# Performance work log

Hardware: AMD Instinct MI355X
Metric: run time of the kernel (lower is better)

The kernel has to match this reference:

```python
"""Hybrid parallel-branch backbone for a flow-matching generator over latent tokens.

Runs DEPTH layers of one trunk. Each layer is a single adaLN-modulated mixer sub-layer.
Three softmax token mixers run in parallel on the same normalised input:
  A: grouped-query attention with per-head QK RMS-norm and 2-D axial rotary positions,
  B: multi-head latent attention (low-rank compressed KV, decoupled 2-D rotary key),
  C: differential attention (difference of two softmax maps, learned lambda, per-head subln).
Each branch output is multiplied by its own SiLU gate path, projected to D_MODEL,
merged by per-channel sigmoid gates, and passed through one output projection.
Context tokens are an un-noised prefix that shares all layer weights, is modulated by
c_ctx, and reads only context keys; latent queries read all context keys plus all
latent keys in one softmax.

Inputs:  x (BATCH, SEQ, D_MODEL), c (BATCH, D_MODEL), ctx (BATCH, CTX_LEN, D_MODEL),
         c_ctx (D_MODEL,), per-layer parameters stacked on a leading DEPTH axis.
Output:  latent stream (BATCH, SEQ, D_MODEL).
"""
import math
import jax
import jax.numpy as jnp
from jax import lax
import numpy as np

D_MODEL = 2048
BATCH = 4
SEQ = 4096
DEPTH = 4

GRID_W = 64
CTX_LEN = 256
Q_BLOCK = 128
ROPE_THETA = 10000.0
EPS = 1e-6

HEAD_DIM = 128
BRANCH_WIDTH = 1024
N_BRANCHES = 3
GQA_HEADS = 8
GQA_KV_HEADS = 2
GQA_GROUP = GQA_HEADS // GQA_KV_HEADS
MLA_HEADS = 8
MLA_NOPE = 128
MLA_ROPE = 64
MLA_V = 128
MLA_KV_RANK = 512
DIFF_HEADS = 8
DIFF_QK = 64
DIFF_V = 128

IN_SIZES = (
    GQA_HEADS * HEAD_DIM,
    GQA_KV_HEADS * HEAD_DIM,
    GQA_KV_HEADS * HEAD_DIM,
    MLA_HEADS * (MLA_NOPE + MLA_ROPE),
    MLA_KV_RANK,
    MLA_ROPE,
    DIFF_HEADS * 2 * DIFF_QK,
    DIFF_HEADS * 2 * DIFF_QK,
    DIFF_HEADS * DIFF_V,
    N_BRANCHES * BRANCH_WIDTH,
    N_BRANCHES * D_MODEL,
)
IN_COLS = sum(IN_SIZES)


def rms_norm(x, w):
    x32 = x.astype(jnp.float32)
    y = x32 * lax.rsqrt(jnp.mean(jnp.square(x32), axis=-1, keepdims=True) + EPS)
    return (y * w.astype(jnp.float32)).astype(x.dtype)


def axial_rope_tables(pos_row, pos_col, rot_dim):
    axis_dim = rot_dim // 2
    inv_freq = ROPE_THETA ** (-jnp.arange(0, axis_dim, 2, dtype=jnp.float32) / axis_dim)
    ang_r = pos_row[:, None] * inv_freq
    ang_c = pos_col[:, None] * inv_freq
    ang = jnp.concatenate([ang_r, ang_r, ang_c, ang_c], axis=-1)
    return jnp.cos(ang), jnp.sin(ang)


def rotate_half(x):
    x1, x2 = jnp.split(x, 2, axis=-1)
    return jnp.concatenate([-x2, x1], axis=-1)


def apply_axial_rope(x, tab):
    cos, sin = tab
    shape = (cos.shape[0],) + (1,) * (x.ndim - 3) + (cos.shape[1],)
    cos = cos.reshape(shape).astype(x.dtype)
    sin = sin.reshape(shape).astype(x.dtype)
    xr, xc = jnp.split(x, 2, axis=-1)
    rot = jnp.concatenate([rotate_half(xr), rotate_half(xc)], axis=-1)
    return x * cos + rot * sin


def attn_probs(q, k):
    s = jnp.einsum('bqhgd,bkhd->bhgqk', q.astype(jnp.float32), k.astype(jnp.float32))
    return jax.nn.softmax(s * (q.shape[-1] ** -0.5), axis=-1)


def attn_apply(p, v):
    return jnp.einsum('bhgqk,bkhd->bqhgd', p.astype(v.dtype), v)


def sweep_query_blocks(fn, qs):
    b, n = qs[0].shape[:2]
    nblk = n // Q_BLOCK
    to_blocks = lambda a: jnp.moveaxis(a.reshape((b, nblk, Q_BLOCK) + a.shape[2:]), 1, 0)
    from_blocks = lambda a: jnp.moveaxis(a, 0, 1).reshape((b, n) + a.shape[3:])
    out = lax.map(fn, tuple(to_blocks(q) for q in qs))
    return jax.tree_util.tree_map(from_blocks, out)


def stream_qkv(h, p, tabs):
    b, n, _ = h.shape
    splits = [int(i) for i in np.cumsum(IN_SIZES)[:-1]]
    (gq, gk, gv, mq, mckv, mkr, dq, dk, dv, gate_in, merge_in) = jnp.split(h @ p['w_in'], splits, axis=-1)
    gq = rms_norm(gq.reshape(b, n, GQA_KV_HEADS, GQA_GROUP, HEAD_DIM), p['gqa_q_norm'])
    gk = rms_norm(gk.reshape(b, n, GQA_KV_HEADS, HEAD_DIM), p['gqa_k_norm'])
    gv = gv.reshape(b, n, GQA_KV_HEADS, HEAD_DIM)
    mq = mq.reshape(b, n, MLA_HEADS, 1, MLA_NOPE + MLA_ROPE)
    mq_nope = rms_norm(mq[..., :MLA_NOPE], p['mla_q_nope_norm'])
    mq_rope = rms_norm(mq[..., MLA_NOPE:], p['mla_q_rope_norm'])
    c_kv = rms_norm(mckv, p['mla_kv_norm'])
    mk_nope = rms_norm((c_kv @ p['mla_w_uk']).reshape(b, n, MLA_HEADS, MLA_NOPE), p['mla_k_nope_norm'])
    mv = (c_kv @ p['mla_w_uv']).reshape(b, n, MLA_HEADS, MLA_V)
    mk_rope = rms_norm(mkr, p['mla_k_rope_norm'])[:, :, None, :]
    dq = rms_norm(dq.reshape(b, n, DIFF_HEADS, 2, DIFF_QK), p['diff_q_norm'])
    dk = rms_norm(dk.reshape(b, n, DIFF_HEADS, 2, DIFF_QK), p['diff_k_norm'])
    dv = dv.reshape(b, n, DIFF_HEADS, DIFF_V)
    if tabs is not None:
        gq = apply_axial_rope(gq, tabs[HEAD_DIM])
        gk = apply_axial_rope(gk, tabs[HEAD_DIM])
        mq_rope = apply_axial_rope(mq_rope, tabs[MLA_ROPE])
        mk_rope = apply_axial_rope(mk_rope, tabs[MLA_ROPE])
        dq = apply_axial_rope(dq, tabs[DIFF_QK])
        dk = apply_axial_rope(dk, tabs[DIFF_QK])
    mq = jnp.concatenate([mq_nope, mq_rope], axis=-1)
    mk = jnp.concatenate([mk_nope, jnp.broadcast_to(mk_rope, (b, n, MLA_HEADS, MLA_ROPE))], axis=-1)
    queries = (gq, mq, dq[:, :, :, 0:1, :], dq[:, :, :, 1:2, :])
    kv = (gk, gv, mk, mv, dk[:, :, :, 0, :], dk[:, :, :, 1, :], dv)
    return queries, kv, gate_in, merge_in


def attend_all(queries, kv, lam):
    gq, mq, dq1, dq2 = queries
    gk, gv, mk, mv, dk1, dk2, dv = kv
    o_a = attn_apply(attn_probs(gq, gk), gv)
    o_b = attn_apply(attn_probs(mq, mk), mv)
    o_c = attn_apply(attn_probs(dq1, dk1) - lam * attn_probs(dq2, dk2), dv)
    return o_a, o_b, o_c


def merge_branches(outs, gate_in, merge_in, p, lam_init):
    o_a, o_b, o_c = outs
    b, n = gate_in.shape[:2]
    o_c = rms_norm(o_c.reshape(b, n, DIFF_HEADS, DIFF_V), p['diff_subln']) * (1.0 - lam_init)
    branches = (o_a.reshape(b, n, BRANCH_WIDTH), o_b.reshape(b, n, BRANCH_WIDTH), o_c.reshape(b, n, BRANCH_WIDTH))
    g = jnp.split(jax.nn.silu(gate_in), N_BRANCHES, axis=-1)
    m = jnp.split(jax.nn.sigmoid(merge_in + p['b_merge']), N_BRANCHES, axis=-1)
    y = (m[0] * ((branches[0] * g[0]) @ p['w_br_gqa'])
         + m[1] * ((branches[1] * g[1]) @ p['w_br_mla'])
         + m[2] * ((branches[2] * g[2]) @ p['w_br_diff']))
    return y @ p['w_out']


def setup_inputs(seed: int = 0) -> dict:
    key = jax.random.key(seed)
    ks = jax.random.split(key, 32)
    counter = iter(range(32))

    def nrm(shape, scale):
        return jax.random.normal(ks[next(counter)], shape, jnp.float32) * scale

    def gain(dim):
        return 1.0 + nrm((DEPTH, dim), 0.02)

    L = DEPTH
    return {
        'x': nrm((BATCH, SEQ, D_MODEL), 1.0),
        'c': nrm((BATCH, D_MODEL), 1.0),
        'ctx': nrm((BATCH, CTX_LEN, D_MODEL), 1.0),
        'c_ctx': nrm((D_MODEL,), 1.0),
        'norm_w': gain(D_MODEL),
        'w_ada': nrm((L, D_MODEL, 3 * D_MODEL), 0.5 * D_MODEL ** -0.5),
        'b_ada': nrm((L, 3 * D_MODEL), 0.01),
        'w_in': nrm((L, D_MODEL, IN_COLS), D_MODEL ** -0.5),
        'b_merge': nrm((L, N_BRANCHES * D_MODEL), 0.01),
        'gqa_q_norm': gain(HEAD_DIM),
        'gqa_k_norm': gain(HEAD_DIM),
        'mla_q_nope_norm': gain(MLA_NOPE),
        'mla_q_rope_norm': gain(MLA_ROPE),
        'mla_kv_norm': gain(MLA_KV_RANK),
        'mla_w_uk': nrm((L, MLA_KV_RANK, MLA_HEADS * MLA_NOPE), MLA_KV_RANK ** -0.5),
        'mla_w_uv': nrm((L, MLA_KV_RANK, MLA_HEADS * MLA_V), MLA_KV_RANK ** -0.5),
        'mla_k_nope_norm': gain(MLA_NOPE),
        'mla_k_rope_norm': gain(MLA_ROPE),
        'diff_q_norm': gain(DIFF_QK),
        'diff_k_norm': gain(DIFF_QK),
        'diff_lambda_q1': nrm((L, DIFF_QK), 0.1),
        'diff_lambda_k1': nrm((L, DIFF_QK), 0.1),
        'diff_lambda_q2': nrm((L, DIFF_QK), 0.1),
        'diff_lambda_k2': nrm((L, DIFF_QK), 0.1),
        'diff_subln': gain(DIFF_V),
        'w_br_gqa': nrm((L, BRANCH_WIDTH, D_MODEL), BRANCH_WIDTH ** -0.5),
        'w_br_mla': nrm((L, BRANCH_WIDTH, D_MODEL), BRANCH_WIDTH ** -0.5),
        'w_br_diff': nrm((L, BRANCH_WIDTH, D_MODEL), BRANCH_WIDTH ** -0.5),
        'w_out': nrm((L, D_MODEL, D_MODEL), D_MODEL ** -0.5),
    }


def reference(x, c, ctx, c_ctx, norm_w, w_ada, b_ada, w_in, b_merge,
              gqa_q_norm, gqa_k_norm,
              mla_q_nope_norm, mla_q_rope_norm, mla_kv_norm, mla_w_uk, mla_w_uv,
              mla_k_nope_norm, mla_k_rope_norm,
              diff_q_norm, diff_k_norm, diff_lambda_q1, diff_lambda_k1,
              diff_lambda_q2, diff_lambda_k2, diff_subln,
              w_br_gqa, w_br_mla, w_br_diff, w_out):
    n = x.shape[1]
    rows = n // GRID_W
    pos_row = jnp.repeat(jnp.arange(rows, dtype=jnp.float32), GRID_W)
    pos_col = jnp.tile(jnp.arange(GRID_W, dtype=jnp.float32), rows)
    tabs = {d: axial_rope_tables(pos_row, pos_col, d) for d in (HEAD_DIM, MLA_ROPE, DIFF_QK)}

    silu_c = jax.nn.silu(c)
    silu_cc = jax.nn.silu(c_ctx)
    for l in range(DEPTH):
        p = dict(
            w_in=w_in[l], b_merge=b_merge[l],
            gqa_q_norm=gqa_q_norm[l], gqa_k_norm=gqa_k_norm[l],
            mla_q_nope_norm=mla_q_nope_norm[l], mla_q_rope_norm=mla_q_rope_norm[l],
            mla_kv_norm=mla_kv_norm[l], mla_w_uk=mla_w_uk[l], mla_w_uv=mla_w_uv[l],
            mla_k_nope_norm=mla_k_nope_norm[l], mla_k_rope_norm=mla_k_rope_norm[l],
            diff_q_norm=diff_q_norm[l], diff_k_norm=diff_k_norm[l], diff_subln=diff_subln[l],
            w_br_gqa=w_br_gqa[l], w_br_mla=w_br_mla[l], w_br_diff=w_br_diff[l], w_out=w_out[l],
        )
        shift, scale, gate = jnp.split(silu_c @ w_ada[l] + b_ada[l], 3, axis=-1)
        shift_c, scale_c, gate_c = jnp.split(silu_cc @ w_ada[l] + b_ada[l], 3, axis=-1)
        h_lat = rms_norm(x, norm_w[l]) * (1.0 + scale[:, None, :]) + shift[:, None, :]
        h_ctx = rms_norm(ctx, norm_w[l]) * (1.0 + scale_c) + shift_c

        q_lat, kv_lat, gate_lat, merge_lat = stream_qkv(h_lat, p, tabs)
        q_ctx, kv_ctx, gate_ctx, merge_ctx = stream_qkv(h_ctx, p, None)

        lam_init = 0.8 - 0.6 * math.exp(-0.3 * l)
        lam = (jnp.exp(jnp.sum(diff_lambda_q1[l].astype(jnp.float32) * diff_lambda_k1[l].astype(jnp.float32)))
               - jnp.exp(jnp.sum(diff_lambda_q2[l].astype(jnp.float32) * diff_lambda_k2[l].astype(jnp.float32)))
               + lam_init)

        kv_all = tuple(jnp.concatenate([kc, kl], axis=1) for kc, kl in zip(kv_ctx, kv_lat))
        o_lat = sweep_query_blocks(lambda qb: attend_all(qb, kv_all, lam), q_lat)
        out_lat = merge_branches(o_lat, gate_lat, merge_lat, p, lam_init)
        if l < DEPTH - 1:
            o_ctx = attend_all(q_ctx, kv_ctx, lam)
            out_ctx = merge_branches(o_ctx, gate_ctx, merge_ctx, p, lam_init)
            ctx = ctx + gate_c * out_ctx
        x = x + gate[:, None, :] * out_lat
    return x
```

## Files before the change

### kernel.hip

```cpp
#include <hip/hip_runtime.h>
#include <hip/hip_cooperative_groups.h>
#include <cstdio>
#include <cstdint>
namespace cg = cooperative_groups;

#ifndef MK_MASK
#define MK_MASK 127
#endif
#ifndef MK_ATYPE
#define MK_ATYPE 7
#endif
#ifndef MK_G1T
#define MK_G1T 127
#endif
#ifndef ATT_SD_A
#define ATT_SD_A 2
#endif
#ifndef ATT_SD_B
#define ATT_SD_B 1
#endif
#ifndef ATT_SD_C
#define ATT_SD_C 2
#endif
#ifndef ATT_DBL_B
#define ATT_DBL_B true
#endif
#ifndef ATT_DBL
#define ATT_DBL false
#endif
#ifndef QKT_GRP
#define QKT_GRP 0
#endif
#ifndef MK_COOP
#define MK_COOP 1
#endif

#define LAS __attribute__((address_space(3)))
typedef unsigned short bf16_t;
typedef short bf16x8 __attribute__((ext_vector_type(8)));
typedef short s16x4 __attribute__((ext_vector_type(4)));
typedef float f32x4 __attribute__((ext_vector_type(4)));
typedef float f32x16 __attribute__((ext_vector_type(16)));
typedef unsigned u32x4 __attribute__((ext_vector_type(4)));
typedef unsigned u32x2 __attribute__((ext_vector_type(2)));

constexpr int DM = 2048, NBATCH = 4, SEQ = 4096, CTXL = 256, DEPTH = 4;
constexpr int MLAT = NBATCH * SEQ, MCTX = NBATCH * CTXL, MTOT = MLAT + MCTX;
constexpr int INC = 15936, NIN = 16128;
constexpr float EPS = 1e-6f;
#ifndef MK_REP_ST
#define MK_REP_ST -1
#endif
constexpr int PPL = 5;
constexpr int NPH = 1 + PPL * DEPTH;

constexpr size_t alignup(size_t x) { return (x + 255) / 256 * 256; }
constexpr size_t WS_MOD = 0;
constexpr size_t WS_TC64 = WS_MOD + alignup((size_t)DEPTH * 5 * 6144 * 4);
constexpr size_t WS_TS64 = WS_TC64 + 4096, WS_TC128 = WS_TS64 + 4096, WS_TS128 = WS_TC128 + 8192;
constexpr size_t WS_LAM = WS_TS128 + 8192;
constexpr size_t WS_BAR = WS_LAM + 256;
constexpr size_t WS_CNT = WS_BAR + 16384;
constexpr size_t CNT_BYTES = (size_t)DEPTH * 68 * 256;
constexpr size_t WS_WIN = WS_CNT + CNT_BYTES;
constexpr size_t WS_WUP = WS_WIN + (size_t)DEPTH * NIN * DM * 2;
constexpr size_t WS_WBR = WS_WUP + (size_t)DEPTH * 2048 * 512 * 2;
constexpr size_t WS_WOUT = WS_WBR + (size_t)DEPTH * 2048 * 3072 * 2;
constexpr size_t WS_H = WS_WOUT + (size_t)DEPTH * 2048 * 2048 * 2;
constexpr size_t WS_QA = WS_H + (size_t)MTOT * 2048 * 2;
constexpr size_t WS_KA = WS_QA + (size_t)MTOT * 1024 * 2;
constexpr size_t WS_VA = WS_KA + (size_t)MTOT * 256 * 2;
constexpr size_t WS_QB = WS_VA + (size_t)MTOT * 256 * 2;
constexpr size_t WS_KB = WS_QB + (size_t)MTOT * 1536 * 2;
constexpr size_t WS_CKV = WS_KB + (size_t)MTOT * 1536 * 2;
constexpr size_t WS_VB = WS_CKV + (size_t)MTOT * 512 * 2;
constexpr size_t WS_QC = WS_VB + (size_t)MTOT * 1024 * 2;
constexpr size_t WS_KC = WS_QC + (size_t)MTOT * 1024 * 2;
constexpr size_t WS_VC = WS_KC + (size_t)MTOT * 1024 * 2;
constexpr size_t WS_GATE = WS_VC + (size_t)MTOT * 1024 * 2;
constexpr size_t WS_MRG = WS_GATE + (size_t)MTOT * 3072 * 2;
constexpr size_t WS_BR = WS_MRG + (size_t)MTOT * 6144 * 2;
constexpr size_t WS_Y = WS_BR + (size_t)MTOT * 3072 * 2;
constexpr size_t WS_SS = WS_Y + (size_t)MTOT * 2048 * 2;
constexpr size_t WS_CTXW = WS_SS + (size_t)MTOT * 8 * 4;
constexpr size_t WS_SCR = WS_CTXW + (size_t)MCTX * DM * 4;
constexpr size_t WS_END = WS_SCR + (size_t)256 * 64 * 512 * 4;

constexpr int RING_BYTES = 131072, XCH_OFF = RING_BYTES, LDS_BYTES = 147456;

__device__ __forceinline__ float bf2f(unsigned h) { return __uint_as_float(h << 16); }
__device__ __forceinline__ unsigned cvt_pk_bf16(float lo, float hi) { unsigned r; asm volatile("v_cvt_pk_bf16_f32 %0, %1, %2" : "=v"(r) : "v"(lo), "v"(hi)); return r; }
__device__ __forceinline__ float wave_sum(float v) {
#pragma unroll
    for (int o = 1; o < 64; o <<= 1) v += __shfl_xor(v, o);
    return v;
}
__device__ __forceinline__ float sigm_f(float x) { return __builtin_amdgcn_rcpf(1.f + __builtin_amdgcn_exp2f(-1.4426950408889634f * x)); }
__device__ __forceinline__ float silu_f(float x) { return x * sigm_f(x); }
__device__ __forceinline__ unsigned cvt_pk_bf16_safe(float lo, float hi) { unsigned r; asm volatile("s_nop 1\n\tv_cvt_pk_bf16_f32 %0, %1, %2" : "=v"(r) : "v"(lo), "v"(hi)); return r; }
__device__ __forceinline__ void store8_safe(bf16_t* p, f32x4 a, f32x4 b) {
    u32x4 w; w.x = cvt_pk_bf16_safe(a[0], a[1]); w.y = cvt_pk_bf16_safe(a[2], a[3]); w.z = cvt_pk_bf16_safe(b[0], b[1]); w.w = cvt_pk_bf16_safe(b[2], b[3]);
    *(u32x4*)p = w;
}
__device__ __forceinline__ void store8(bf16_t* p, f32x4 a, f32x4 b) {
    u32x4 w; w.x = cvt_pk_bf16(a[0], a[1]); w.y = cvt_pk_bf16(a[2], a[3]); w.z = cvt_pk_bf16(b[0], b[1]); w.w = cvt_pk_bf16(b[2], b[3]);
    *(u32x4*)p = w;
}

namespace pg8 {
constexpr int BM = 256, BK = 64, HALF = 128, HTB = HALF * BK * 2, NXCD = 8, WGM = 8;
__host__ __device__ __forceinline__ int lds_byte(int r, int c) { const int st = (r >> 4) * 2 + (c >> 5), rr = r & 15, cc = c & 31, ob = rr * 64 + cc * 2; return st * 1024 + (ob ^ (((ob >> 9) & 1) << 5)); }
__host__ __device__ __forceinline__ void stage_rc(int b, int& R, int& C) { const int st = b / 1024, sb = b % 1024, swz = sb ^ (((sb >> 9) & 1) << 5); R = (st >> 1) * 16 + swz / 64; C = (st & 1) * 32 + (swz % 64) / 2; }
__host__ __device__ __forceinline__ int perm32(int rho) { const int n = rho >> 4, i = rho & 15; return 8 * (i >> 2) + 4 * n + (i & 3); }

struct Unit { int pm, pn; };
struct Gemm { const bf16_t* A; const bf16_t* Bt; int M, N, K; };
struct StaticOrder {
    int nM, nN, nwg, G, c, fixed, fpm, fpn;
    __device__ void init(int M, int N, int G_, int c_) { nM = M / BM; nN = N / BM; nwg = nM * nN; G = G_; c = c_; fixed = 0; fpm = 0; fpn = 0; }
    __device__ void init_one(int pm, int pn) { nM = 1; nN = 1; nwg = 1; G = 1; c = 0; fixed = 1; fpm = pm; fpn = pn; }
    __device__ bool next(int i, Unit& u) const {
        if (fixed) { if (i > 0) return false; u.pm = fpm; u.pn = fpn; return true; }
        const long L = (long)i * G + c; if (L >= nwg) return false;
        int wgid = (int)L; { const int q = nwg / NXCD, r = nwg % NXCD, xcd = wgid % NXCD, off = wgid / NXCD; wgid = (xcd < r ? xcd * (q + 1) : r * (q + 1) + (xcd - r) * q) + off; }
        const int nig = WGM * nN, gid = wgid / nig, fm = gid * WGM, gsz = (nM - fm) < WGM ? (nM - fm) : WGM;
        u.pm = fm + ((wgid % nig) % gsz); u.pn = (wgid % nig) / gsz; return true;
    }
};

template <class Epi>
__device__ __forceinline__ void gemm_phase(LAS unsigned char* lds, const Gemm g, const StaticOrder& S, const Epi& E, const int tid) {
    const int wid = __builtin_amdgcn_readfirstlane(tid >> 6), lane = tid & 63, wr = wid >> 2, wc = wid & 3, fr = lane & 15, fq = lane >> 4;
    const int K = g.K, nt = K / BK;
    unsigned voffA[2], voffB[2];
#pragma unroll
    for (int i = 0; i < 2; ++i) { int R, C; stage_rc(tid * 16 + i * 8192, R, C); const int Rb = (R & ~31) + perm32(R & 31);
        voffA[i] = (unsigned)(R * K + C) * 2u; voffB[i] = (unsigned)(Rb * K + C) * 2u; }
    const size_t kstep = (size_t)(BK * 2);
    const size_t hstep = (size_t)HALF * K * 2;
    const size_t tstep = 2 * hstep;
    const unsigned ldsw = (unsigned)wid * 1024u;
    const int aoff = lds_byte(wr * 64 + fr, fq * 8), boff = lds_byte(wc * 32 + fr, fq * 8);
#define PG8_SA(b, h) (((b) * 2 + (h)) * HTB)
#define PG8_SB(b, h) ((4 + (b) * 2 + (h)) * HTB)
#define PG8_STAGE(bufoff, gbase, voff) do { _Pragma("unroll") for (int _i = 0; _i < 2; ++_i) \
        __builtin_amdgcn_global_load_lds((const unsigned*)((const char*)(gbase) + (voff)[_i]), (LAS unsigned*)(lds + (bufoff) + ldsw + _i * 8192), 16, 0, 0); } while (0)
#define PG8_LDA(dst, b, h) do { _Pragma("unroll") for (int m = 0; m < 4; ++m) _Pragma("unroll") for (int k = 0; k < 2; ++k) dst[m][k] = *(const LAS bf16x8*)(lds + PG8_SA(b, h) + aoff + m * 2048 + k * 1024); } while (0)
#define PG8_LDB(dst, b, h) do { _Pragma("unroll") for (int n = 0; n < 2; ++n) _Pragma("unroll") for (int k = 0; k < 2; ++k) dst[n][k] = *(const LAS bf16x8*)(lds + PG8_SB(b, h) + boff + n * 2048 + k * 1024); } while (0)
#define PG8_MMA(ai, bj, At, Bt) do { __builtin_amdgcn_s_setprio(1); _Pragma("unroll") for (int m = 0; m < 4; ++m) _Pragma("unroll") for (int n = 0; n < 2; ++n) _Pragma("unroll") for (int k = 0; k < 2; ++k) \
        acc[ai][bj][m][n] = __builtin_amdgcn_mfma_f32_16x16x32_bf16(Bt[n][k], At[m][k], acc[ai][bj][m][n], 0, 0, 0); __builtin_amdgcn_s_setprio(0); } while (0)
#define PG8_WAIT_V(n) asm volatile("s_waitcnt vmcnt(" #n ")" ::: "memory")
#define PG8_WAIT_L(n) asm volatile("s_waitcnt lgkmcnt(" #n ")" ::: "memory")
#define PG8_BAR __builtin_amdgcn_s_barrier()
#define PG8_SCHED __builtin_amdgcn_sched_barrier(0)
    Unit cur, nxt; int ui = 0;
    if (!S.next(0, cur)) return;
    f32x4 acc[2][2][4][2];
#pragma unroll
    for (int a = 0; a < 2; ++a)
#pragma unroll
        for (int b = 0; b < 2; ++b)
#pragma unroll
            for (int m = 0; m < 4; ++m)
#pragma unroll
                for (int n = 0; n < 2; ++n) acc[a][b][m][n] = (f32x4){0.f, 0.f, 0.f, 0.f};
    bf16x8 At[4][2], B0[2][2], B1[2][2];
    const char* cA = (const char*)g.A + (size_t)cur.pm * tstep; const char* cB = (const char*)g.Bt + (size_t)cur.pn * tstep;
    PG8_STAGE(PG8_SB(0, 0), cB, voffB); PG8_STAGE(PG8_SB(0, 1), cB + hstep, voffB); PG8_STAGE(PG8_SA(0, 0), cA, voffA); PG8_STAGE(PG8_SA(0, 1), cA + hstep, voffA);
    if (wr == 1) PG8_BAR;
    PG8_WAIT_V(2); PG8_BAR;
    PG8_STAGE(PG8_SB(1, 0), cB + kstep, voffB); PG8_STAGE(PG8_SA(1, 0), cA + kstep, voffA); PG8_STAGE(PG8_SB(1, 1), cB + hstep + kstep, voffB);
    PG8_WAIT_V(6); PG8_BAR;
    for (;;) {
        const bool has_next = S.next(ui + 1, nxt);
        const char* nA = has_next ? (const char*)g.A + (size_t)nxt.pm * tstep : cA; const char* nB = has_next ? (const char*)g.Bt + (size_t)nxt.pn * tstep : cB;
        for (int t = 0; t < nt; t += 2) {
            const bool last = (t == nt - 2);
            const char* a1 = cA + (size_t)(t + 1) * kstep;
            const char* a2 = last ? nA : cA + (size_t)(t + 2) * kstep; const char* b2 = last ? nB : cB + (size_t)(t + 2) * kstep;
            const char* a3 = a2 + kstep; const char* b3 = b2 + kstep;
            if constexpr (Epi::MID) { if (t == 16 || t == 32) { int fr_ = fr, fq_ = fq, wr_ = wr, wc_ = wc;
                asm volatile("" : "+v"(fr_), "+v"(fq_)); asm volatile("" : "+s"(wr_), "+s"(wc_));
                E.mid(acc, cur, t >> 4, wr_, wc_, fr_, fq_); PG8_WAIT_V(0); PG8_SCHED; } }
            PG8_LDB(B0, 0, 0); PG8_LDB(B1, 0, 1); PG8_SCHED; PG8_LDA(At, 0, 0); PG8_STAGE(PG8_SA(1, 1), a1 + hstep, voffA);
            PG8_WAIT_V(8); PG8_WAIT_L(0); PG8_BAR; PG8_MMA(0, 0, At, B0); PG8_MMA(0, 1, At, B1); PG8_BAR; PG8_SCHED;
            PG8_LDA(At, 0, 1); PG8_STAGE(PG8_SB(0, 0), b2, voffB); PG8_STAGE(PG8_SB(0, 1), b2 + hstep, voffB); PG8_STAGE(PG8_SA(0, 0), a2, voffA);
            PG8_WAIT_V(8); PG8_WAIT_L(0); PG8_BAR; PG8_MMA(1, 0, At, B0); PG8_MMA(1, 1, At, B1); PG8_BAR; PG8_SCHED;
            PG8_LDB(B0, 1, 0); PG8_LDB(B1, 1, 1); PG8_SCHED; PG8_LDA(At, 1, 0); PG8_STAGE(PG8_SA(0, 1), a2 + hstep, voffA);
            PG8_WAIT_V(8); PG8_WAIT_L(0); PG8_BAR; PG8_MMA(0, 0, At, B0); PG8_MMA(0, 1, At, B1); PG8_BAR; PG8_SCHED;
            PG8_LDA(At, 1, 1); PG8_STAGE(PG8_SB(1, 0), b3, voffB); PG8_STAGE(PG8_SB(1, 1), b3 + hstep, voffB); PG8_STAGE(PG8_SA(1, 0), a3, voffA);
            PG8_WAIT_V(8); PG8_WAIT_L(0); PG8_BAR; PG8_MMA(1, 0, At, B0); PG8_MMA(1, 1, At, B1); PG8_BAR; PG8_SCHED;
        }
        if (wr == 0) PG8_BAR;
        { int fr_ = fr, fq_ = fq, wr_ = wr, wc_ = wc, wid_ = wid;
          asm volatile("" : "+v"(fr_), "+v"(fq_)); asm volatile("" : "+s"(wr_), "+s"(wc_), "+s"(wid_));
          E(acc, cur, wr_, wc_, fr_, fq_, wid_); }
        if (!has_next) break;
#pragma unroll
        for (int a = 0; a < 2; ++a)
#pragma unroll
            for (int b = 0; b < 2; ++b)
#pragma unroll
                for (int m = 0; m < 4; ++m)
#pragma unroll
                    for (int n = 0; n < 2; ++n) acc[a][b][m][n] = (f32x4){0.f, 0.f, 0.f, 0.f};
        cur = nxt; cA = nA; cB = nB; ++ui;
        if (wr == 1) PG8_BAR;
    }
    PG8_WAIT_V(0);
    PG8_BAR;
#undef PG8_SA
#undef PG8_SB
#undef PG8_STAGE
#undef PG8_LDA
#undef PG8_LDB
#undef PG8_MMA
// ... 420 lines not shown
        *(u32x2*)(op + (size_t)i * 2 * 3072) = w;
    }
}

__device__ __forceinline__ void attn_item(const AttnBufs& T, int type, int b, int h, int qrow0, int NT, LAS char* lds, int tid_) {
    asm volatile("" : "+v"(tid_));
    const int tid = tid_, wid = __builtin_amdgcn_readfirstlane(tid >> 6), lane = tid & 63, r32 = lane & 31, hi = lane >> 5;
    const int rowc = MLAT + b * CTXL, rowl = b * SEQ;
    LAS float* li = (LAS float*)(lds + att::LI_OFF) + wid * 64;
    constexpr float LOG2E = 1.4426950408889634f;
    const size_t orow0 = (size_t)qrow0 + wid * 32;
    if (type == 0 && (MK_ATYPE & 1)) {
        f32x16 o[4]; float l_reg; float rli[16];
        att::attn_pass<128, ATT_DBL>(T.QA + (size_t)qrow0 * 1024 + h * 128, 1024, T.KA + (h >> 2) * 128, 256, T.VA + (h >> 2) * 128, 256, rowc, rowl, NT,
                            0.08838834764831845f * LOG2E, T.lamv[1], o, l_reg, lds, tid);
        att::row_recip(l_reg, rli, li, r32, hi);
#pragma unroll
        for (int d0 = 0; d0 < 4; ++d0)
#pragma unroll
            for (int r = 0; r < 16; ++r) o[d0][r] *= rli[r];
        attn_out<false>(T, o, 0, h, orow0, lds, wid, lane, r32, hi);
    } else if (type == 1 && (MK_ATYPE & 2)) {
        f32x16 o[4]; float l_reg; float rli[16];
        att::attn_pass<192, false>(T.QB + (size_t)qrow0 * 1536 + h * 192, 1536, T.KB + h * 192, 1536, T.VB + h * 128, 1024, rowc, rowl, NT,
                            0.07216878364870323f * LOG2E, T.lamv[2], o, l_reg, lds, tid);
        att::row_recip(l_reg, rli, li, r32, hi);
#pragma unroll
        for (int d0 = 0; d0 < 4; ++d0)
#pragma unroll
            for (int r = 0; r < 16; ++r) o[d0][r] *= rli[r];
        attn_out<false>(T, o, 1, h, orow0, lds, wid, lane, r32, hi);
    } else if (MK_ATYPE & 4) {
        f32x16 o[4]; float l_reg; float rli[16];
        att::attn_pass<64, ATT_DBL>(T.QC + (size_t)qrow0 * 1024 + h * 128, 1024, T.KC + h * 128, 1024, T.VC + h * 128, 1024, rowc, rowl, NT,
                           0.125f * LOG2E, T.lamv[3], o, l_reg, lds, tid);
        att::row_recip(l_reg, rli, li, r32, hi);
        f32x4* scr = (f32x4*)(T.SCR + ((size_t)blockIdx.x * 512 + tid) * 64);
#pragma unroll
        for (int d0 = 0; d0 < 4; ++d0)
#pragma unroll
            for (int q = 0; q < 4; ++q) scr[d0 * 4 + q] = (f32x4){o[d0][q * 4] * rli[q * 4], o[d0][q * 4 + 1] * rli[q * 4 + 1], o[d0][q * 4 + 2] * rli[q * 4 + 2], o[d0][q * 4 + 3] * rli[q * 4 + 3]};
        att::attn_pass<64, ATT_DBL>(T.QC + (size_t)qrow0 * 1024 + h * 128 + 64, 1024, T.KC + h * 128 + 64, 1024, T.VC + h * 128, 1024, rowc, rowl, NT,
                           0.125f * LOG2E, T.lamv[3], o, l_reg, lds, tid);
        att::row_recip(l_reg, rli, li, r32, hi);
        const float lam = T.lamv[0];
#pragma unroll
        for (int d0 = 0; d0 < 4; ++d0)
#pragma unroll
            for (int q = 0; q < 4; ++q) { const f32x4 a = scr[d0 * 4 + q];
#pragma unroll
                for (int j = 0; j < 4; ++j) o[d0][q * 4 + j] = a[j] - lam * (o[d0][q * 4 + j] * rli[q * 4 + j]); }
        attn_out<true>(T, o, 2, h, orow0, lds, wid, lane, r32, hi);
    }
}

__device__ __forceinline__ void transpose_item(const float* __restrict__ W, int ldw, int k0, int srccol4, const float* __restrict__ kscale,
                                               bf16_t* __restrict__ WT, int ldt, int n0, int kdst0, LAS float* scr, int lane) {
    const int ks = lane >> 4, n4 = (lane & 15) * 4;
#pragma unroll 8
    for (int i = 0; i < 16; ++i) { const int kk = 4 * i + ks;
        f32x4 v = srccol4 >= 0 ? *(const f32x4*)(W + (size_t)(k0 + kk) * ldw + srccol4) : (f32x4){0.f, 0.f, 0.f, 0.f};
        if (kscale) v = v * kscale[k0 + kk];
        LAS float* d = scr + kk * 65 + n4; d[0] = v[0]; d[1] = v[1]; d[2] = v[2]; d[3] = v[3]; }
    asm volatile("s_waitcnt lgkmcnt(0)" ::: "memory");
    const int nn = lane & 7, c = lane >> 3;
#pragma unroll
    for (int j = 0; j < 8; ++j) { const int n = nn + 8 * j; const LAS float* s = scr + (8 * c) * 65 + n;
        u32x4 o; o.x = cvt_pk_bf16(s[0 * 65], s[1 * 65]); o.y = cvt_pk_bf16(s[2 * 65], s[3 * 65]); o.z = cvt_pk_bf16(s[4 * 65], s[5 * 65]); o.w = cvt_pk_bf16(s[6 * 65], s[7 * 65]);
        *(u32x4*)(WT + (size_t)(n0 + n) * ldt + kdst0 + k0 + 8 * c) = o; }
    asm volatile("s_waitcnt lgkmcnt(0)" ::: "memory");
}
__device__ const float INVF32[16] = {1.000000000e+00f, 5.623413324e-01f, 3.162277639e-01f, 1.778279394e-01f, 1.000000015e-01f, 5.623413250e-02f, 3.162277490e-02f, 1.778279431e-02f,
    9.999999776e-03f, 5.623413250e-03f, 3.162277630e-03f, 1.778279431e-03f, 1.000000047e-03f, 5.623413017e-04f, 3.162277571e-04f, 1.778279402e-04f};
__device__ const float INVF64[32] = {1.000000000e+00f, 7.498942614e-01f, 5.623413324e-01f, 4.216965139e-01f, 3.162277639e-01f, 2.371373773e-01f, 1.778279394e-01f, 1.333521307e-01f,
    1.000000015e-01f, 7.498941571e-02f, 5.623413250e-02f, 4.216965288e-02f, 3.162277490e-02f, 2.371373773e-02f, 1.778279431e-02f, 1.333521493e-02f, 9.999999776e-03f, 7.498941850e-03f,
    5.623413250e-03f, 4.216964822e-03f, 3.162277630e-03f, 2.371373586e-03f, 1.778279431e-03f, 1.333521446e-03f, 1.000000047e-03f, 7.498942432e-04f, 5.623413017e-04f, 4.216965172e-04f,
    3.162277571e-04f, 2.371373703e-04f, 1.778279402e-04f, 1.333521504e-04f};
__device__ __forceinline__ void sincos_d(double x, float& s, float& c) {
    const double twopi = 6.283185307179586476925;
    const double k = __builtin_rint(x / twopi), r = x - k * twopi, r2 = r * r;
    double st = r, ct = 1.0, ss = r, cs = 1.0;
    for (int n = 1; n <= 16; ++n) { ct *= -r2 / (double)((2 * n - 1) * (2 * n)); st *= -r2 / (double)((2 * n) * (2 * n + 1)); cs += ct; ss += st; }
    s = (float)ss; c = (float)cs;
}
__device__ __forceinline__ float absmax_n(const float* w, int n) { float m = 0.f; for (int i = 0; i < n; ++i) m = fmaxf(m, fabsf(w[i])); return m; }

typedef unsigned v4u_unused_t;
#define XB_TMO      128
#define XB_XCNT(j)  (256  + 64 * (j))
#define XB_XSUB(j)  (1280 + 64 * (j))
#define XB_XGEN(j)  (2304 + 64 * (j))
#define XB_TOP      3328
#define XB_TOPGEN   3392
#define XCD_BAR_WORDS 3456
#define XB_SPIN_CAP (1u << 18)

__device__ __forceinline__ unsigned xb_ld(unsigned* p)              { return __hip_atomic_load(p, __ATOMIC_RELAXED, __HIP_MEMORY_SCOPE_AGENT); }
__device__ __forceinline__ unsigned xb_add(unsigned* p, unsigned v) { return __hip_atomic_fetch_add(p, v, __ATOMIC_RELAXED, __HIP_MEMORY_SCOPE_AGENT); }
__device__ __forceinline__ unsigned xb_xcc_id() { return (unsigned)__builtin_amdgcn_s_getreg((3 << 11) | 20) & 0xFu; }
#define XB_SPIN(cond, bar) do { unsigned _sp = 0; while (cond) { __builtin_amdgcn_s_sleep(1); \
    if ((++_sp & 255u) == 0u) { if (xb_ld(&(bar)[XB_TMO])) break; if (_sp > XB_SPIN_CAP) { atomicAdd(&(bar)[XB_TMO], 1u); break; } } } } while (0)

struct XcdBarrier {
    unsigned* bar; unsigned x;
    volatile LAS unsigned* st;
};

__device__ __forceinline__ XcdBarrier xcd_barrier_post(unsigned* bar, volatile LAS unsigned* st) {
    XcdBarrier b; b.bar = bar; b.x = xb_xcc_id(); b.st = st;
    if (threadIdx.x == 0) (void)xb_add(&bar[XB_XCNT(b.x)], 1u);
    return b;
}
__device__ __forceinline__ void xcd_barrier_complete(unsigned* bar, unsigned x, unsigned& nloc, unsigned& nx) {
    const unsigned G = gridDim.x * gridDim.y * gridDim.z;
    unsigned sum, cnt, mine, sp = 0u;
    for (;;) {
        sum = 0u; cnt = 0u; mine = 0u;
#pragma unroll
        for (unsigned j = 0; j < 16; ++j) { const unsigned c = xb_ld(&bar[XB_XCNT(j)]); sum += c; cnt += (c > 0u) ? 1u : 0u; mine = (j == x) ? c : mine; }
        if (sum == G) break;
        __builtin_amdgcn_s_sleep(1);
        if ((++sp & 255u) == 0u) { if (xb_ld(&bar[XB_TMO])) break; if (sp > XB_SPIN_CAP) { atomicAdd(&bar[XB_TMO], 1u); break; } }
    }
    nloc = mine > 0u ? mine : 1u; nx = cnt > 0u ? cnt : 1u;
}

__device__ __forceinline__ void xcd_barrier(const XcdBarrier& b) {
    asm volatile("s_waitcnt vmcnt(0)" ::: "memory");
    __syncthreads();
    if (threadIdx.x == 0) {
        unsigned* bar = b.bar;
        __builtin_amdgcn_s_waitcnt(0);
        unsigned nloc = b.st[0], nx = b.st[1];
        if (nloc == 0u) { xcd_barrier_complete(bar, b.x, nloc, nx); b.st[0] = nloc; b.st[1] = nx; }
        const unsigned old = xb_add(&bar[XB_XSUB(b.x)], 1u);
        const unsigned gen = old / nloc;
        if (old + 1u == (gen + 1u) * nloc) {
            __builtin_amdgcn_fence(__ATOMIC_RELEASE, "agent");
            asm volatile("s_waitcnt vmcnt(0)" ::: "memory");
            const unsigned og = xb_add(&bar[XB_TOP], 1u);
            const unsigned tg = og / nx;
            if (og + 1u == (tg + 1u) * nx) xb_add(&bar[XB_TOPGEN], 1u);
            else XB_SPIN(xb_ld(&bar[XB_TOPGEN]) == tg, bar);
            __builtin_amdgcn_fence(__ATOMIC_ACQUIRE, "agent");
            xb_add(&bar[XB_XGEN(b.x)], 1u);
            asm volatile("s_waitcnt vmcnt(0)" ::: "memory");
        } else {
            XB_SPIN(xb_ld(&bar[XB_XGEN(b.x)]) == gen, bar);
            __builtin_amdgcn_fence(__ATOMIC_ACQUIRE, "agent");
            asm volatile("s_waitcnt vmcnt(0)" ::: "memory");
        }
    }
    __syncthreads();
}

struct Args { const float* in[29]; float* out; unsigned char* ws; int ph_lo, ph_hi, coop, pad; };

__global__ void __launch_bounds__(512, 2) mega_fwd(Args args) {
    extern __shared__ __attribute__((aligned(16))) unsigned char lds_raw[];
    LAS unsigned char* lds = (LAS unsigned char*)lds_raw;
    const int G = gridDim.x, bx = blockIdx.x;
    const int vcu = (G % 8 == 0) ? (bx % 8) * (G / 8) + bx / 8 : bx;
    unsigned char* ws = args.ws;
    float* MOD = (float*)(ws + WS_MOD);
    float* TC64 = (float*)(ws + WS_TC64); float* TS64 = (float*)(ws + WS_TS64); float* TC128 = (float*)(ws + WS_TC128); float* TS128 = (float*)(ws + WS_TS128);
    float* LAM = (float*)(ws + WS_LAM);
    bf16_t* WIN = (bf16_t*)(ws + WS_WIN); bf16_t* WUP = (bf16_t*)(ws + WS_WUP); bf16_t* WBR = (bf16_t*)(ws + WS_WBR); bf16_t* WOUT = (bf16_t*)(ws + WS_WOUT);
    bf16_t* H = (bf16_t*)(ws + WS_H); bf16_t* QA = (bf16_t*)(ws + WS_QA); bf16_t* KA = (bf16_t*)(ws + WS_KA); bf16_t* VA = (bf16_t*)(ws + WS_VA);
    bf16_t* QB = (bf16_t*)(ws + WS_QB); bf16_t* KB = (bf16_t*)(ws + WS_KB); bf16_t* CKV = (bf16_t*)(ws + WS_CKV); bf16_t* VB = (bf16_t*)(ws + WS_VB);
    bf16_t* QC = (bf16_t*)(ws + WS_QC); bf16_t* KC = (bf16_t*)(ws + WS_KC); bf16_t* VC = (bf16_t*)(ws + WS_VC);
    bf16_t* GATE = (bf16_t*)(ws + WS_GATE); bf16_t* MRG = (bf16_t*)(ws + WS_MRG); bf16_t* BR = (bf16_t*)(ws + WS_BR); bf16_t* Y = (bf16_t*)(ws + WS_Y);
    float* SS = (float*)(ws + WS_SS); float* CTXW = (float*)(ws + WS_CTXW); float* SCR = (float*)(ws + WS_SCR);
    LAS float* xch = (LAS float*)(lds + XCH_OFF);
    volatile LAS unsigned* bst = (volatile LAS unsigned*)(lds + XCH_OFF + 4096);
    if (threadIdx.x < 2) bst[threadIdx.x] = 0u;
    __syncthreads();
    XcdBarrier bar = xcd_barrier_post((unsigned*)(ws + WS_BAR), bst);

    for (int ph = args.ph_lo; ph < args.ph_hi; ++ph) {
        int tid = threadIdx.x; asm volatile("" : "+v"(tid));
        const int lane = tid & 63, wave = __builtin_amdgcn_readfirstlane(tid >> 6);
        if (ph == 0 && (MK_MASK & 1)) {
            {
                LAS float* sc = (LAS float*)lds;
                LAS float* red = (LAS float*)(lds + 65536);
                for (int i = tid; i < 5 * DM; i += 512) { const float v = i < 4 * DM ? args.in[1][i] : args.in[3][i - 4 * DM]; sc[i] = silu_f(v); }
                __syncthreads();
                for (int it = bx; it < DEPTH * 96; it += G) {
                    const int l = it / 96, n0 = (it % 96) * 64;
                    const float* W = args.in[5] + (size_t)l * DM * 6144 + n0 + lane;
                    float a0 = 0.f, a1 = 0.f, a2 = 0.f, a3 = 0.f, a4 = 0.f;
                    const int kb = wave * 256;
#pragma unroll 8
                    for (int k = 0; k < 256; ++k) { const float wv = W[(size_t)(kb + k) * 6144];
                        a0 += sc[kb + k] * wv; a1 += sc[DM + kb + k] * wv; a2 += sc[2 * DM + kb + k] * wv; a3 += sc[3 * DM + kb + k] * wv; a4 += sc[4 * DM + kb + k] * wv; }
                    red[(wave * 5 + 0) * 64 + lane] = a0; red[(wave * 5 + 1) * 64 + lane] = a1; red[(wave * 5 + 2) * 64 + lane] = a2; red[(wave * 5 + 3) * 64 + lane] = a3; red[(wave * 5 + 4) * 64 + lane] = a4;
                    __syncthreads();
                    if (tid < 320) { const int i = tid >> 6; float s = 0.f;
                        for (int w8 = 0; w8 < 8; ++w8) s += red[(w8 * 5 + i) * 64 + lane];
                        MOD[((size_t)l * 5 + i) * 6144 + n0 + lane] = s + args.in[6][(size_t)l * 6144 + n0 + lane]; }
                    __syncthreads();
                }
            }
            if (bx == 1 % G) {
                for (int i = tid; i < 64 * 16; i += 512) { const int pos = i >> 4, f = i & 15; const float ang = (float)pos * INVF32[f]; float s, c; sincos_d((double)ang, s, c); TC64[i] = c; TS64[i] = s; }
                for (int i = tid; i < 64 * 32; i += 512) { const int pos = i >> 5, f = i & 31; const float ang = (float)pos * INVF64[f]; float s, c; sincos_d((double)ang, s, c); TC128[i] = c; TS128[i] = s; }
            }
            if (bx == 2 % G && tid < DEPTH) {
                const int l = tid;
                float s1 = 0.f, s2 = 0.f;
                for (int i = 0; i < 64; ++i) { s1 += args.in[20][l * 64 + i] * args.in[21][l * 64 + i]; s2 += args.in[22][l * 64 + i] * args.in[23][l * 64 + i]; }
                const float lam_init = 0.8f - 0.6f * expf(-0.3f * (float)l);
                LAM[l * 4 + 0] = expf(s1) - expf(s2) + lam_init;
                const float mAq = absmax_n(args.in[9] + l * 128, 128), mAk = absmax_n(args.in[10] + l * 128, 128);
                const float mBqn = absmax_n(args.in[11] + l * 128, 128), mBqr = absmax_n(args.in[12] + l * 64, 64), mBkn = absmax_n(args.in[16] + l * 128, 128), mBkr = absmax_n(args.in[17] + l * 64, 64);
                const float mCq = absmax_n(args.in[18] + l * 64, 64), mCk = absmax_n(args.in[19] + l * 64, 64);
                const float L2E = 1.4426950408889634f;
                LAM[l * 4 + 1] = -(sqrtf(128.f) * mAq * mAk) * L2E;
                LAM[l * 4 + 2] = -(sqrtf(128.f * mBqn * mBqn + 64.f * mBqr * mBqr) * sqrtf(128.f * mBkn * mBkn + 64.f * mBkr * mBkr) * 0.07216878364870323f) * L2E;
                LAM[l * 4 + 3] = -(8.f * mCq * mCk) * L2E;
            }
            __syncthreads();
            {
                LAS float* scr = (LAS float*)(lds + wave * 16640);
                const int gw = vcu * 8 + wave, NGW = G * 8;
                constexpr int I_IN = 32 * (NIN / 64), I_UP = 8 * 32, I_BR = 3 * 16 * 32, I_OUT = 32 * 32, I_L = I_IN + I_UP + I_BR + I_OUT;
                const int n4 = (lane & 15) * 4;
                for (int it = gw; it < DEPTH * I_L; it += NGW) {
                    const int l = it / I_L; int r = it % I_L;
                    if (r < I_IN) { const int nb = r % (NIN / 64), kb = r / (NIN / 64); const int n0 = nb * 64;
                        transpose_item(args.in[7] + (size_t)l * DM * INC, INC, kb * 64, in_src_col(n0 + n4), nullptr, WIN + (size_t)l * NIN * DM, DM, n0, 0, scr, lane); continue; }
                    r -= I_IN;
                    if (r < I_UP) { const int nb = r % 32, kb = r / 32; const int n0 = nb * 64; const int sc_ = up_src_col(n0 + n4);
                        const float* W = (sc_ < 1024 ? args.in[14] : args.in[15]) + (size_t)l * 512 * 1024;
                        transpose_item(W, 1024, kb * 64, sc_ & 1023, args.in[13] + l * 512, WUP + (size_t)l * 2048 * 512, 512, n0, 0, scr, lane); continue; }
                    r -= I_UP;
                    if (r < I_BR) { const int br = r / (16 * 32), r2 = r % (16 * 32); const int nb = r2 % 32, kb = r2 / 32; const int n0 = nb * 64;
                        transpose_item(args.in[25 + br] + (size_t)l * 1024 * DM, DM, kb * 64, n0 + n4, nullptr, WBR + (size_t)l * 2048 * 3072, 3072, n0, br * 1024, scr, lane); continue; }
                    r -= I_BR;
                    { const int nb = r % 32, kb = r / 32; const int n0 = nb * 64;
                      transpose_item(args.in[28] + (size_t)l * DM * DM, DM, kb * 64, n0 + n4, nullptr, WOUT + (size_t)l * DM * DM, DM, n0, 0, scr, lane); }
                }
            }
        } else {
            const int l = (ph - 1) / PPL, st = (ph - 1) % PPL;
            const float* xsrc = (l == 0) ? args.in[0] : args.out;
            const float* csrc = (l == 0) ? args.in[2] : CTXW;
            const float* modl = MOD + (size_t)l * 5 * 6144;
            const int Mrows = (l == DEPTH - 1) ? MLAT : MTOT;
            if (st == 0 && (MK_MASK & 2)) {
                const float* nw = args.in[4] + (size_t)l * DM;
                for (int row = bx * 8 + wave; row < MTOT; row += G * 8) {
                    const bool lat = row < MLAT; const int mi = lat ? (row >> 12) : 4;
                    const f32x4* xr = (const f32x4*)(lat ? xsrc + (size_t)row * DM : csrc + (size_t)(row - MLAT) * DM) + lane;
                    f32x4 v[8]; float s = 0.f;
#pragma unroll
                    for (int j = 0; j < 8; ++j) { v[j] = xr[64 * j]; s += (v[j][0] * v[j][0] + v[j][1] * v[j][1]) + (v[j][2] * v[j][2] + v[j][3] * v[j][3]); }
                    const float rinv = rsqrtf(wave_sum(s) * (1.f / DM) + EPS);
                    const f32x4* sh = (const f32x4*)(modl + mi * 6144) + lane; const f32x4* scl = (const f32x4*)(modl + mi * 6144 + DM) + lane; const f32x4* nwp = (const f32x4*)nw + lane;
                    u32x2* o8 = (u32x2*)(H + (size_t)row * DM) + lane;
#pragma unroll
                    for (int j = 0; j < 8; ++j) { const f32x4 y = v[j] * rinv * nwp[64 * j] * (scl[64 * j] + 1.f) + sh[64 * j];
                        u32x2 w; w.x = cvt_pk_bf16(y[0], y[1]); w.y = cvt_pk_bf16(y[2], y[3]); o8[64 * j] = w; }
                }
            } else if (st == 1 && (MK_MASK & 4)) {
                pg8::Gemm g{H, WIN + (size_t)l * NIN * DM, MTOT, NIN, DM}; pg8::StaticOrder S; S.init(MTOT, NIN, G, bx);
                EpiIn E{QA, KA, VA, QB, KB, CKV, QC, KC, VC, GATE, MRG, SS,
                        args.in[9] + l * 128, args.in[10] + l * 128, args.in[11] + l * 128, args.in[12] + l * 64, args.in[17] + l * 64, args.in[18] + l * 64, args.in[19] + l * 64,
                        args.in[8] + (size_t)l * 6144, TC64, TS64, TC128, TS128, xch};
                pg8::gemm_phase<EpiIn>(lds, g, S, E, tid);
            } else if (st == 2 && (MK_MASK & 8)) {
                pg8::Gemm g{CKV, WUP + (size_t)l * 2048 * 512, MTOT, 2048, 512}; pg8::StaticOrder S; S.init(MTOT, 2048, G, bx);
                EpiUp E{KB, VB, SS, args.in[16] + l * 128, xch};
                pg8::gemm_phase<EpiUp>(lds, g, S, E, tid);
            } else if (st == 3 && (MK_MASK & 16)) {
                AttnBufs T{QA, KA, VA, QB, KB, VB, QC, KC, VC, GATE, BR, SCR, LAM + l * 4, args.in[24] + l * 128, 0.8f - 0.6f * expf(-0.3f * (float)l)};
                const int nctx = (l < DEPTH - 1) ? 96 : 0;
                for (int k = 0;; ++k) {
                    int type, b, h, qrow0, NT;
                    if (G == 256) {
                        if (k < 6) { const int id = (k & 1) * 256 + vcu; type = k >> 1; b = id >> 7; h = (id >> 4) & 7; qrow0 = b * SEQ + (id & 15) * 256; NT = 68; }
                        else if (k == 6 && bx < nctx) { type = bx >> 5; b = (bx >> 3) & 3; h = bx & 7; qrow0 = MLAT + b * CTXL; NT = 4; }
                        else break;
                    } else {
                        const int it = bx + k * G; if (it >= 1536 + nctx) break;
                        if (it < 1536) { const int id = it & 511; type = it >> 9; b = id >> 7; h = (id >> 4) & 7; qrow0 = b * SEQ + (id & 15) * 256; NT = 68; }
                        else { const int c = it - 1536; type = c >> 5; b = (c >> 3) & 3; h = c & 7; qrow0 = MLAT + b * CTXL; NT = 4; }
                    }
                    attn_item(T, type, b, h, qrow0, NT, (LAS char*)lds, tid);
                }
                __syncthreads();
            } else {
                unsigned* CNT = (unsigned*)(ws + WS_CNT) + (size_t)l * 68 * 64;
                const bool merged = (G == 256) && args.coop;
                const bool ctxl = l < DEPTH - 1;
                pg8::Gemm g3{BR, WBR + (size_t)l * 2048 * 3072, Mrows, 2048, 3072}; EpiBr E3{MRG, Y};
                pg8::Gemm g4{Y, WOUT + (size_t)l * DM * DM, Mrows, DM, DM}; EpiOut E4{xsrc, csrc, args.out, CTXW, modl};
                for (int part = 0; part < 2; ++part) {
                    pg8::StaticOrder S;
                    if (!merged) { if (part) break; S.init(Mrows, 2048, G, bx); }
                    else if (part == 0) S.init(MLAT, 2048, G, bx);
                    else { if (!(ctxl && bx < 32)) break; S.init_one(64 + (bx >> 3), bx & 7); }
                    { int t2 = threadIdx.x; asm volatile("" : "+v"(t2)); pg8::gemm_phase<EpiBr>(lds, g3, S, E3, t2); }
                    if (merged && threadIdx.x == 0) {
                        __builtin_amdgcn_fence(__ATOMIC_RELEASE, "agent");
                        asm volatile("s_waitcnt vmcnt(0)" ::: "memory");
                        pg8::Unit u; for (int i = 0; S.next(i, u); ++i) __hip_atomic_fetch_add(&CNT[u.pm * 64], 1u, __ATOMIC_RELAXED, __HIP_MEMORY_SCOPE_AGENT);
                    }
                }
                if (!merged && args.coop) xcd_barrier(bar);
                for (int part = 0; part < 2; ++part) {
                    pg8::StaticOrder S;
                    if (!merged) { if (part) break; S.init(Mrows, DM, G, bx); }
                    else if (part == 0) S.init(MLAT, DM, G, bx);
                    else { if (!(ctxl && bx >= 32 && bx < 64)) break; S.init_one(64 + ((bx - 32) >> 3), bx & 7); }
                    if (merged) {
                        if (threadIdx.x == 0) {
                            pg8::Unit u;
                            for (int i = 0; S.next(i, u); ++i) { unsigned sp = 0;
                                while (__hip_atomic_load(&CNT[u.pm * 64], __ATOMIC_RELAXED, __HIP_MEMORY_SCOPE_AGENT) < 8u) { __builtin_amdgcn_s_sleep(1); if (++sp > (1u << 22)) break; } }
                            __builtin_amdgcn_fence(__ATOMIC_ACQUIRE, "agent");
                            asm volatile("s_waitcnt vmcnt(0)" ::: "memory");
                        }
                        __syncthreads();
                    }
                    { int t2 = threadIdx.x; asm volatile("" : "+v"(t2)); pg8::gemm_phase<EpiOut>(lds, g4, S, E4, t2); }
                }
            }
        }
        if (ph + 1 < args.ph_hi) { if (args.coop) { if (ph == 0) cg::this_grid().sync(); else xcd_barrier(bar); } }
    }
}

extern "C" void kernel_launch(void* const* d_in, const int* in_sizes, int n_in, void* d_out, int out_size, void* d_ws, size_t ws_size, hipStream_t stream) {
    static int grid = 0;
    if (grid == 0) {
        if (n_in != 29 || in_sizes[0] != MLAT * DM || out_size != MLAT * DM || ws_size < WS_END) {
            fprintf(stderr, "kernel_launch: unexpected shapes: n_in %d in0 %d out %d ws %zu (need %zu)\n", n_in, n_in > 0 ? in_sizes[0] : -1, out_size, ws_size, (size_t)WS_END); grid = -1; return; }
        int dev = 0, cus = 0, per_cu = 0;
        if (hipGetDevice(&dev) != hipSuccess || hipDeviceGetAttribute(&cus, hipDeviceAttributeMultiprocessorCount, dev) != hipSuccess) { grid = -1; return; }
        if (hipFuncSetAttribute((const void*)mega_fwd, hipFuncAttributeMaxDynamicSharedMemorySize, LDS_BYTES) != hipSuccess) { fprintf(stderr, "kernel_launch: hipFuncSetAttribute failed\n"); grid = -1; return; }
        if (hipOccupancyMaxActiveBlocksPerMultiprocessor(&per_cu, (const void*)mega_fwd, 512, LDS_BYTES) != hipSuccess || per_cu < 1) { fprintf(stderr, "kernel_launch: occupancy query gives %d\n", per_cu); per_cu = 1; }
        (void)hipGetLastError();
        grid = cus * 1;
    }
    if (grid < 0) return;
    Args a{};
    for (int i = 0; i < 29; ++i) a.in[i] = (const float*)d_in[i];
    a.out = (float*)d_out; a.ws = (unsigned char*)d_ws;
#if MK_COOP
    if (hipMemsetAsync((char*)d_ws + WS_BAR, 0, 16384 + CNT_BYTES, stream) != hipSuccess) { fprintf(stderr, "kernel_launch: memset of the barrier words failed\n"); return; }
    a.ph_lo = 0; a.ph_hi = NPH; a.coop = 1;
    void* kargs[] = {&a};
    hipError_t e = hipLaunchCooperativeKernel((const void*)mega_fwd, dim3(grid), dim3(512), kargs, LDS_BYTES, stream);
    if (e != hipSuccess) fprintf(stderr, "kernel_launch: cooperative launch failed: %s (grid %d)\n", hipGetErrorString(e), grid);
#else
    for (int ph = 0; ph < NPH; ++ph) {
        a.ph_lo = ph; a.ph_hi = ph + 1; a.coop = 0;
        hipLaunchKernelGGL(mega_fwd, dim3(grid), dim3(512), LDS_BYTES, stream, a);
    }
    const hipError_t le = hipPeekAtLastError();
    if (le != hipSuccess) fprintf(stderr, "kernel_launch: launch failed: %s\n", hipGetErrorName(le));
#endif
}
```

Baseline: 11.68 ms.

## Fuse next layer's adaLN norm into output-projection phase with per-row-block counters

Measured after the change: 11.62 ms. Within noise of the previous version (-0.5%).

```diff
diff --git a/kernel.hip b/kernel.hip
--- a/kernel.hip
+++ b/kernel.hip
@@ -52,7 +52,7 @@
 #define MK_REP_ST -1
 #endif
 constexpr int PPL = 5;
-constexpr int NPH = 1 + PPL * DEPTH;
+constexpr int NPH = 2 + 4 * DEPTH;
 
 constexpr size_t alignup(size_t x) { return (x + 255) / 256 * 256; }
 constexpr size_t WS_MOD = 0;
@@ -61,7 +61,7 @@
 constexpr size_t WS_LAM = WS_TS128 + 8192;
 constexpr size_t WS_BAR = WS_LAM + 256;
 constexpr size_t WS_CNT = WS_BAR + 16384;
-constexpr size_t CNT_BYTES = (size_t)DEPTH * 68 * 256;
+constexpr size_t CNT_BYTES = (size_t)2 * DEPTH * 68 * 256;
 constexpr size_t WS_WIN = WS_CNT + CNT_BYTES;
 constexpr size_t WS_WUP = WS_WIN + (size_t)DEPTH * NIN * DM * 2;
 constexpr size_t WS_WBR = WS_WUP + (size_t)DEPTH * 2048 * 512 * 2;
@@ -788,6 +788,45 @@
         }
     }
     __syncthreads();
+}
+
+__device__ __forceinline__ void p1_row(int row, const float* __restrict__ xsrc, const float* __restrict__ csrc, const float* __restrict__ modl, const float* __restrict__ nw,
+                                       bf16_t* __restrict__ H, int lane) {
+    const bool lat = row < MLAT; const int mi = lat ? (row >> 12) : 4;
+    const f32x4* xr = (const f32x4*)(lat ? xsrc + (size_t)row * DM : csrc + (size_t)(row - MLAT) * DM) + lane;
+    f32x4 v[8]; float s = 0.f;
+#pragma unroll
+    for (int j = 0; j < 8; ++j) { v[j] = xr[64 * j]; s += (v[j][0] * v[j][0] + v[j][1] * v[j][1]) + (v[j][2] * v[j][2] + v[j][3] * v[j][3]); }
+    const float rinv = rsqrtf(wave_sum(s) * (1.f / DM) + EPS);
+    const f32x4* sh = (const f32x4*)(modl + mi * 6144) + lane; const f32x4* scl = (const f32x4*)(modl + mi * 6144 + DM) + lane; const f32x4* nwp = (const f32x4*)nw + lane;
+    u32x2* o8 = (u32x2*)(H + (size_t)row * DM) + lane;
+#pragma unroll
+    for (int j = 0; j < 8; ++j) { const f32x4 y = v[j] * rinv * nwp[64 * j] * (scl[64 * j] + 1.f) + sh[64 * j];
+        u32x2 w; w.x = cvt_pk_bf16(y[0], y[1]); w.y = cvt_pk_bf16(y[2], y[3]); o8[64 * j] = w; }
+}
+
+__device__ __forceinline__ void p1_row2(int rowA, int rowB, const float* __restrict__ xsrc, const float* __restrict__ csrc, const float* __restrict__ modl,
+                                        const float* __restrict__ nw, bf16_t* __restrict__ H, int lane) {
+    if (rowB < 0) { p1_row(rowA, xsrc, csrc, modl, nw, H, lane); return; }
+    const bool latA = rowA < MLAT, latB = rowB < MLAT; const int miA = latA ? (rowA >> 12) : 4, miB = latB ? (rowB >> 12) : 4;
+    const f32x4* xa = (const f32x4*)(latA ? xsrc + (size_t)rowA * DM : csrc + (size_t)(rowA - MLAT) * DM) + lane;
+    const f32x4* xb = (const f32x4*)(latB ? xsrc + (size_t)rowB * DM : csrc + (size_t)(rowB - MLAT) * DM) + lane;
+    f32x4 va[8], vb[8]; float sa = 0.f, sb = 0.f;
+#pragma unroll
+    for (int j = 0; j < 8; ++j) { va[j] = xa[64 * j]; vb[j] = xb[64 * j]; }
+#pragma unroll
+    for (int j = 0; j < 8; ++j) { sa += (va[j][0] * va[j][0] + va[j][1] * va[j][1]) + (va[j][2] * va[j][2] + va[j][3] * va[j][3]);
+                                  sb += (vb[j][0] * vb[j][0] + vb[j][1] * vb[j][1]) + (vb[j][2] * vb[j][2] + vb[j][3] * vb[j][3]); }
+    const float ra = rsqrtf(wave_sum(sa) * (1.f / DM) + EPS), rb = rsqrtf(wave_sum(sb) * (1.f / DM) + EPS);
+    const f32x4* nwp = (const f32x4*)nw + lane;
+    const f32x4* sha = (const f32x4*)(modl + miA * 6144) + lane; const f32x4* sca = (const f32x4*)(modl + miA * 6144 + DM) + lane;
+    const f32x4* shb = (const f32x4*)(modl + miB * 6144) + lane; const f32x4* scb = (const f32x4*)(modl + miB * 6144 + DM) + lane;
+    u32x2* oa = (u32x2*)(H + (size_t)rowA * DM) + lane; u32x2* ob = (u32x2*)(H + (size_t)rowB * DM) + lane;
+#pragma unroll
+    for (int j = 0; j < 8; ++j) { const f32x4 w4 = nwp[64 * j];
+        const f32x4 ya = va[j] * ra * w4 * (sca[64 * j] + 1.f) + sha[64 * j], yb = vb[j] * rb * w4 * (scb[64 * j] + 1.f) + shb[64 * j];
+        u32x2 wa, wb; wa.x = cvt_pk_bf16(ya[0], ya[1]); wa.y = cvt_pk_bf16(ya[2], ya[3]); wb.x = cvt_pk_bf16(yb[0], yb[1]); wb.y = cvt_pk_bf16(yb[2], yb[3]);
+        oa[64 * j] = wa; ob[64 * j] = wb; }
 }
 
 struct Args { const float* in[29]; float* out; unsigned char* ws; int ph_lo, ph_hi, coop, pad; };
@@ -879,26 +918,14 @@
                 }
             }
         } else {
-            const int l = (ph - 1) / PPL, st = (ph - 1) % PPL;
+            const int l = (ph == 1) ? 0 : (ph - 2) / 4, st = (ph == 1) ? 0 : 1 + (ph - 2) % 4;
             const float* xsrc = (l == 0) ? args.in[0] : args.out;
             const float* csrc = (l == 0) ? args.in[2] : CTXW;
             const float* modl = MOD + (size_t)l * 5 * 6144;
             const int Mrows = (l == DEPTH - 1) ? MLAT : MTOT;
             if (st == 0 && (MK_MASK & 2)) {
                 const float* nw = args.in[4] + (size_t)l * DM;
-                for (int row = bx * 8 + wave; row < MTOT; row += G * 8) {
-                    const bool lat = row < MLAT; const int mi = lat ? (row >> 12) : 4;
-                    const f32x4* xr = (const f32x4*)(lat ? xsrc + (size_t)row * DM : csrc + (size_t)(row - MLAT) * DM) + lane;
-                    f32x4 v[8]; float s = 0.f;
-#pragma unroll
-                    for (int j = 0; j < 8; ++j) { v[j] = xr[64 * j]; s += (v[j][0] * v[j][0] + v[j][1] * v[j][1]) + (v[j][2] * v[j][2] + v[j][3] * v[j][3]); }
-                    const float rinv = rsqrtf(wave_sum(s) * (1.f / DM) + EPS);
-                    const f32x4* sh = (const f32x4*)(modl + mi * 6144) + lane; const f32x4* scl = (const f32x4*)(modl + mi * 6144 + DM) + lane; const f32x4* nwp = (const f32x4*)nw + lane;
-                    u32x2* o8 = (u32x2*)(H + (size_t)row * DM) + lane;
-#pragma unroll
-                    for (int j = 0; j < 8; ++j) { const f32x4 y = v[j] * rinv * nwp[64 * j] * (scl[64 * j] + 1.f) + sh[64 * j];
-                        u32x2 w; w.x = cvt_pk_bf16(y[0], y[1]); w.y = cvt_pk_bf16(y[2], y[3]); o8[64 * j] = w; }
-                }
+                for (int row = bx * 8 + wave; row < MTOT; row += G * 16) { const int rb = row + G * 8; p1_row2(row, rb < MTOT ? rb : -1, xsrc, csrc, modl, nw, H, lane); }
             } else if (st == 1 && (MK_MASK & 4)) {
                 pg8::Gemm g{H, WIN + (size_t)l * NIN * DM, MTOT, NIN, DM}; pg8::StaticOrder S; S.init(MTOT, NIN, G, bx);
                 EpiIn E{QA, KA, VA, QB, KB, CKV, QC, KC, VC, GATE, MRG, SS,
@@ -961,6 +988,30 @@
                         __syncthreads();
                     }
                     { int t2 = threadIdx.x; asm volatile("" : "+v"(t2)); pg8::gemm_phase<EpiOut>(lds, g4, S, E4, t2); }
+                    if (merged && ctxl && threadIdx.x == 0) {
+                        __builtin_amdgcn_fence(__ATOMIC_RELEASE, "agent");
+                        asm volatile("s_waitcnt vmcnt(0)" ::: "memory");
+                        pg8::Unit u; for (int i = 0; S.next(i, u); ++i) __hip_atomic_fetch_add(&CNT[(DEPTH * 68 + u.pm) * 64], 1u, __ATOMIC_RELAXED, __HIP_MEMORY_SCOPE_AGENT);
+                    }
+                }
+                if (l < DEPTH - 1) {
+                    const float* nw1 = args.in[4] + (size_t)(l + 1) * DM; const float* mod1 = MOD + (size_t)(l + 1) * 5 * 6144;
+                    int t3 = threadIdx.x; asm volatile("" : "+v"(t3));
+                    const int lane3 = t3 & 63, wave3 = __builtin_amdgcn_readfirstlane(t3 >> 6);
+                    if (merged) {
+                        const int r0 = 68 * bx;
+                        if (threadIdx.x == 0) {
+                            for (int pm = r0 >> 8; pm <= (r0 + 67) >> 8; ++pm) { unsigned sp = 0;
+                                while (__hip_atomic_load(&CNT[(DEPTH * 68 + pm) * 64], __ATOMIC_RELAXED, __HIP_MEMORY_SCOPE_AGENT) < 8u) { __builtin_amdgcn_s_sleep(1); if (++sp > (1u << 22)) break; } }
+                            __builtin_amdgcn_fence(__ATOMIC_ACQUIRE, "agent");
+                            asm volatile("s_waitcnt vmcnt(0)" ::: "memory");
+                        }
+                        __syncthreads();
+                        for (int row = r0 + wave3; row < r0 + 68; row += 16) { const int rb = row + 8; p1_row2(row, rb < r0 + 68 ? rb : -1, args.out, CTXW, mod1, nw1, H, lane3); }
+                    } else {
+                        if (args.coop) xcd_barrier(bar);
+                        for (int row = bx * 8 + wave3; row < MTOT; row += G * 16) { const int rb = row + G * 8; p1_row2(row, rb < MTOT ? rb : -1, args.out, CTXW, mod1, nw1, H, lane3); }
+                    }
                 }
             }
         }
```
